# Kernel optimization log

Measured on AMD Instinct MI355X. Metric: run time of the kernel, lower is better.

The kernel has to match this reference:

```python
"""Hybrid bidirectional encoder block: parallel multi-scale pooling mixer and bidirectional RWKV-7 time mixer
merged by per-channel sigmoid gates, then a squared-ReLU MLP, then a final RMSNorm.

Inputs:  x_prompt (BATCH, SEQ, D_MODEL), x_sample (DEC_BATCH, DEC_SEQ, D_MODEL), per-layer weights stacked on a leading DEPTH axis.
Outputs: (y_prompt (BATCH, SEQ, D_MODEL), y_sample (DEC_BATCH, DEC_SEQ, D_MODEL)), both computed with the same weights.
"""
import jax, jax.numpy as jnp
from jax import lax
import numpy as np

D_MODEL = 1024
BATCH = 32
SEQ = 2048
DEPTH = 1
DEC_BATCH = 2
DEC_SEQ = 16384

POOL_GROUPS = 4
POOL_GROUP_DIM = 128
POOL_WIDTH = POOL_GROUPS * POOL_GROUP_DIM
POOL_WINDOWS = (2, 4, 8, 16)
HEAD_DIM = 64
N_HEADS = D_MODEL // HEAD_DIM
RWKV_WIDTH = N_HEADS * HEAD_DIM
DECAY_LORA = 64
AAA_LORA = 64
GATE_LORA = 128
D_FF = 4 * D_MODEL
N_BRANCHES = 2
RMS_EPS = 1e-6
GN_EPS = 64e-5
L2_EPS = 1e-12

COL_POOL = 0
COL_R = COL_POOL + POOL_WIDTH
COL_K = COL_R + RWKV_WIDTH
COL_V = COL_K + RWKV_WIDTH
COL_W = COL_V + RWKV_WIDTH
COL_A = COL_W + DECAY_LORA
COL_G = COL_A + AAA_LORA
COL_GATE = COL_G + GATE_LORA
IN_COLS = COL_GATE + N_BRANCHES * D_MODEL
SHIFT_WIDTH = COL_GATE - COL_R


def rms_norm(x, g):
    xf = x.astype(jnp.float32)
    y = xf * lax.rsqrt(jnp.mean(xf * xf, axis=-1, keepdims=True) + RMS_EPS)
    return (y * g.astype(jnp.float32)).astype(x.dtype)


def centred_shift_mix(z, mu_prev, mu_next):
    z_prev = jnp.pad(z, ((0, 0), (1, 0), (0, 0)))[:, :-1]
    z_next = jnp.pad(z, ((0, 0), (0, 1), (0, 0)))[:, 1:]
    return z + mu_prev * (z_prev - z) + mu_next * (z_next - z)


def multiscale_pool(u):
    B, S, _ = u.shape
    ug = u.reshape(B, S, POOL_GROUPS, POOL_GROUP_DIM).astype(jnp.float32)
    cs = jnp.concatenate([jnp.zeros((B, 1, POOL_GROUPS, POOL_GROUP_DIM), jnp.float32),
                          jnp.cumsum(ug, axis=1)], axis=1)
    t = np.arange(S)
    outs = []
    for gi, w in enumerate(POOL_WINDOWS):
        lo = np.maximum(t - w // 2, 0)
        hi = np.minimum(t + w // 2 - 1, S - 1)
        cnt = (hi - lo + 1).astype(np.float32)[None, :, None]
        csg = cs[:, :, gi]
        outs.append((csg[:, hi + 1] - csg[:, lo]) / cnt - ug[:, :, gi])
    return jnp.stack(outs, axis=2)


def wkv7_scan(r, k, v, w, kk, a, reverse):
    B, _, H, N = r.shape
    xs = tuple(jnp.moveaxis(t_, 1, 0) for t_ in (r, k, v, w, -kk, kk * a))

    def step(state, inp):
        r_t, k_t, v_t, w_t, a_t, b_t = inp
        sa = jnp.einsum('bhvk,bhk->bhv', state, a_t)
        state = (state * w_t[:, :, None, :] + sa[..., None] * b_t[:, :, None, :]
                 + v_t[..., None] * k_t[:, :, None, :])
        return state, jnp.einsum('bhvk,bhk->bhv', state, r_t)

    s0 = jnp.zeros((B, H, N, N), jnp.float32)
    _, ys = lax.scan(step, s0, xs, reverse=reverse)
    return jnp.moveaxis(ys, 0, 1)


def head_group_norm(y, w, b):
    mean = jnp.mean(y, axis=-1, keepdims=True)
    var = jnp.mean(jnp.square(y - mean), axis=-1, keepdims=True)
    return ((y - mean) * lax.rsqrt(var + GN_EPS) * w.reshape(N_HEADS, HEAD_DIM).astype(jnp.float32)
            + b.reshape(N_HEADS, HEAD_DIM).astype(jnp.float32))


def rwkv_branch(zr, zk, zv, zw, za, zg, k_k, k_a, r_k, w0_f, w_up_f, a0_f, a_up_f,
                w0_b, w_up_b, a0_b, a_up_b, g_up, ln_w, ln_b):
    B, S, _ = zr.shape
    heads = lambda t_: t_.astype(jnp.float32).reshape(B, S, N_HEADS, HEAD_DIM)
    r, k, v = heads(zr), heads(zk), heads(zv)
    kk = heads(zk * k_k)
    kk = kk / jnp.maximum(jnp.linalg.norm(kk, axis=-1, keepdims=True), L2_EPS)
    k_a_h = k_a.reshape(N_HEADS, HEAD_DIM).astype(jnp.float32)
    tw = jnp.tanh(zw)
    y_sum = jnp.zeros_like(r)
    k_sum = jnp.zeros_like(r)
    for w0, w_up, a0, a_up, rev in ((w0_f, w_up_f, a0_f, a_up_f, False),
                                    (w0_b, w_up_b, a0_b, a_up_b, True)):
        w_raw = (w0 + tw @ w_up).astype(jnp.float32)
        w = jnp.exp(-jnp.exp(-jax.nn.softplus(-w_raw) - 0.5))
        a = heads(jax.nn.sigmoid(a0 + za @ a_up))
        k_d = k * (1.0 + (a - 1.0) * k_a_h)
        y_sum = y_sum + wkv7_scan(r, k_d, v, heads(w), kk, a, rev)
        k_sum = k_sum + k_d
    y = head_group_norm(y_sum, ln_w, ln_b)
    y = y + jnp.sum(r * k_sum * r_k.astype(jnp.float32), axis=-1, keepdims=True) * v
    g = jax.nn.sigmoid(zg) @ g_up
    return (y.reshape(B, S, RWKV_WIDTH) * g.astype(jnp.float32)).astype(zr.dtype)


def encoder_layer(x, g_mix, w_in, b_gate, mu_prev, mu_next, pool_w, pool_scale, w_pool_br,
                  k_k, k_a, r_k, w0_f, w_up_f, a0_f, a_up_f, w0_b, w_up_b, a0_b, a_up_b,
                  g_up, ln_w, ln_b, w_rwkv_br, w_out, g_ffn, w_ff1, w_ff2):
    B, S, _ = x.shape
    xn = rms_norm(x, g_mix)
    z = xn @ w_in
    pooled = multiscale_pool(z[..., COL_POOL:COL_R])
    pooled = jnp.einsum('bsgc,gcd->bsgd', pooled, pool_w.astype(jnp.float32))
    pooled = (pooled.reshape(B, S, POOL_WIDTH) * pool_scale.astype(jnp.float32)).astype(x.dtype)
    pool_out = pooled @ w_pool_br
    zs = centred_shift_mix(z[..., COL_R:COL_GATE], mu_prev, mu_next)
    o = lambda c0, c1: zs[..., c0 - COL_R:c1 - COL_R]
    rw = rwkv_branch(o(COL_R, COL_K), o(COL_K, COL_V), o(COL_V, COL_W), o(COL_W, COL_A),
                     o(COL_A, COL_G), o(COL_G, COL_GATE), k_k, k_a, r_k, w0_f, w_up_f, a0_f, a_up_f,
                     w0_b, w_up_b, a0_b, a_up_b, g_up, ln_w, ln_b)
    rwkv_out = rw @ w_rwkv_br
    gates = jax.nn.sigmoid(z[..., COL_GATE:] + b_gate)
    merged = gates[..., :D_MODEL] * pool_out + gates[..., D_MODEL:] * rwkv_out
    x = x + merged @ w_out
    hn = rms_norm(x, g_ffn)
    return x + jnp.square(jax.nn.relu(hn @ w_ff1)) @ w_ff2


def setup_inputs(seed: int = 0) -> dict:
    key = jax.random.key(seed)
    ks = iter(jax.random.split(key, 40))
    nrm = lambda shape, scale: scale * jax.random.normal(next(ks), shape, jnp.float32)
    uni = lambda shape, lo, hi: jax.random.uniform(next(ks), shape, jnp.float32, lo, hi)
    L = DEPTH
    return {
        "x_prompt": nrm((BATCH, SEQ, D_MODEL), 1.0),
        "x_sample": nrm((DEC_BATCH, DEC_SEQ, D_MODEL), 1.0),
        "g_mix": 1.0 + nrm((L, D_MODEL), 0.05),
        "w_in": nrm((L, D_MODEL, IN_COLS), D_MODEL ** -0.5),
        "b_gate": nrm((L, N_BRANCHES * D_MODEL), 0.1),
        "mu_prev": uni((L, SHIFT_WIDTH), 0.1, 0.5),
        "mu_next": uni((L, SHIFT_WIDTH), 0.1, 0.5),
        "pool_w": nrm((L, POOL_GROUPS, POOL_GROUP_DIM, POOL_GROUP_DIM), POOL_GROUP_DIM ** -0.5),
        "pool_scale": 1.0 + nrm((L, POOL_WIDTH), 0.1),
        "w_pool_br": nrm((L, POOL_WIDTH, D_MODEL), POOL_WIDTH ** -0.5),
        "k_k": 0.85 + nrm((L, RWKV_WIDTH), 0.05),
        "k_a": 1.0 + nrm((L, RWKV_WIDTH), 0.05),
        "r_k": nrm((L, N_HEADS, HEAD_DIM), 0.1),
        "w0_f": uni((L, RWKV_WIDTH), -5.0, 1.0),
        "w_up_f": nrm((L, DECAY_LORA, RWKV_WIDTH), 0.5 * DECAY_LORA ** -0.5),
        "a0_f": nrm((L, RWKV_WIDTH), 0.5),
        "a_up_f": nrm((L, AAA_LORA, RWKV_WIDTH), 0.5 * AAA_LORA ** -0.5),
        "w0_b": uni((L, RWKV_WIDTH), -5.0, 1.0),
        "w_up_b": nrm((L, DECAY_LORA, RWKV_WIDTH), 0.5 * DECAY_LORA ** -0.5),
        "a0_b": nrm((L, RWKV_WIDTH), 0.5),
        "a_up_b": nrm((L, AAA_LORA, RWKV_WIDTH), 0.5 * AAA_LORA ** -0.5),
        "g_up": nrm((L, GATE_LORA, RWKV_WIDTH), GATE_LORA ** -0.5),
        "ln_w": 1.0 + nrm((L, RWKV_WIDTH), 0.05),
        "ln_b": nrm((L, RWKV_WIDTH), 0.02),
        "w_rwkv_br": nrm((L, RWKV_WIDTH, D_MODEL), RWKV_WIDTH ** -0.5),
        "w_out": nrm((L, D_MODEL, D_MODEL), D_MODEL ** -0.5),
        "g_ffn": 1.0 + nrm((L, D_MODEL), 0.05),
        "w_ff1": nrm((L, D_MODEL, D_FF), D_MODEL ** -0.5),
        "w_ff2": nrm((L, D_FF, D_MODEL), D_FF ** -0.5),
        "g_final": 1.0 + nrm((D_MODEL,), 0.05),
    }


def reference(x_prompt, x_sample, g_mix, w_in, b_gate, mu_prev, mu_next, pool_w, pool_scale,
              w_pool_br, k_k, k_a, r_k, w0_f, w_up_f, a0_f, a_up_f, w0_b, w_up_b, a0_b, a_up_b,
              g_up, ln_w, ln_b, w_rwkv_br, w_out, g_ffn, w_ff1, w_ff2, g_final):
    def trunk(x):
        for l in range(DEPTH):
            x = encoder_layer(x, g_mix[l], w_in[l], b_gate[l], mu_prev[l], mu_next[l], pool_w[l],
                              pool_scale[l], w_pool_br[l], k_k[l], k_a[l], r_k[l], w0_f[l], w_up_f[l],
                              a0_f[l], a_up_f[l], w0_b[l], w_up_b[l], a0_b[l], a_up_b[l], g_up[l],
                              ln_w[l], ln_b[l], w_rwkv_br[l], w_out[l], g_ffn[l], w_ff1[l], w_ff2[l])
        return rms_norm(x, g_final)

    y_prompt = trunk(x_prompt)
    y_sample = trunk(x_sample)
    return (y_prompt, y_sample)
```

## Files before the change

kernel.hip:

```cpp
#include <hip/hip_runtime.h>
#include <hip/hip_cooperative_groups.h>
#include <cstdio>
namespace cg = cooperative_groups;

#define LAS __attribute__((address_space(3)))
typedef unsigned short bf16_t;
typedef short bf16x8 __attribute__((ext_vector_type(8)));
typedef float f32x4 __attribute__((ext_vector_type(4)));
typedef float f32x2 __attribute__((ext_vector_type(2)));
typedef unsigned u32x4 __attribute__((ext_vector_type(4)));
typedef unsigned u32x2 __attribute__((ext_vector_type(2)));

constexpr int T_TOK = 98304, DM = 1024, TP = 65536;
constexpr int ZLD = 3840;
constexpr int COL_R = 512, COL_K = 1536, COL_V = 2560, COL_W = 3584, COL_A = 3648, COL_G = 3712;
constexpr size_t MiB = 1ull << 20;
constexpr size_t OFF_WIN = 0, OFF_WEFF = 12 * MiB, OFF_WRBR = 13 * MiB, OFF_WOUT = 15 * MiB, OFF_WFF1 = 17 * MiB, OFF_WFF2 = 25 * MiB, OFF_WG = 33 * MiB;
constexpr size_t OFF_ROWSQ = 34 * MiB, OFF_ROWSQ2 = 34 * MiB + 512 * 1024, OFF_QUEUE = 35 * MiB, OFF_BONUS = 36 * MiB;
constexpr size_t OFF_R1 = 48 * MiB, OFF_Z = 240 * MiB;
constexpr size_t OFF_POOLED = OFF_R1, OFF_SG = OFF_R1 + 96 * MiB, OFF_XN2 = OFF_Z, OFF_GATES = OFF_Z + 192 * MiB, OFF_MERGED = OFF_Z + 576 * MiB;
constexpr size_t OFF_X1B = OFF_R1, OFF_X1 = OFF_Z, OFF_HLO = OFF_Z + 384 * MiB;
constexpr size_t U_BYTES = (size_t)T_TOK * 1024 * 2;
constexpr int N_ITEMS = 64 + 1024;

struct Params {
    const float *x_prompt, *x_sample, *g_mix, *w_in, *b_gate, *mu_prev, *mu_next, *pool_w, *pool_scale, *w_pool_br, *k_k, *k_a, *r_k,
        *w0_f, *w_up_f, *a0_f, *a_up_f, *w0_b, *w_up_b, *a0_b, *a_up_b, *g_up, *ln_w, *ln_b, *w_rwkv_br, *w_out, *g_ffn, *w_ff1, *w_ff2, *g_final;
    float* out; unsigned char* ws;
};

__device__ __forceinline__ float bf_lo(unsigned w) { return __uint_as_float(w << 16); }
__device__ __forceinline__ float bf_hi(unsigned w) { return __uint_as_float(w & 0xFFFF0000u); }
__device__ __forceinline__ unsigned pk_bf16(float lo, float hi) { unsigned r; asm("v_cvt_pk_bf16_f32 %0, %1, %2" : "=v"(r) : "v"(lo), "v"(hi)); return r; }
__device__ __forceinline__ float sigmoidf_(float x) { return 1.0f / (1.0f + __expf(-x)); }
template <int CTRL> __device__ __forceinline__ float dppf(float x) { return __int_as_float(__builtin_amdgcn_update_dpp(0, __float_as_int(x), CTRL, 0xF, 0xF, true)); }
__device__ __forceinline__ float red4(float x) { x += dppf<0xB1>(x); x += dppf<0x4E>(x); return x; }
__device__ __forceinline__ float red8(float x) { x = red4(x); x += dppf<0x141>(x); return x; }
__device__ __forceinline__ float red16(float x) { x = red8(x); x += dppf<0x140>(x); return x; }
__device__ __forceinline__ int opaque_tid() { int t = threadIdx.x; asm volatile("" : "+v"(t)); return t; }
__device__ __forceinline__ const float* xrow(const Params& p, int t) { return t < TP ? p.x_prompt + (size_t)t * DM : p.x_sample + (size_t)(t - TP) * DM; }
__device__ __forceinline__ void seq_of(int t, int& base, int& len) { if (t < TP) { base = t & ~2047; len = 2048; } else { base = TP + ((t - TP) & ~16383); len = 16384; } }

namespace pg8 {
constexpr int BM = 256, BK = 64, HALF = 128, HTB = HALF * BK * 2, STAGE_BYTES = 8 * HTB, NXCD = 8, WGM = 8;
__device__ __forceinline__ int lds_byte(int r, int c) { const int st = (r >> 4) * 2 + (c >> 5), rr = r & 15, cc = c & 31, ob = rr * 64 + cc * 2; return st * 1024 + (ob ^ (((ob >> 9) & 1) << 5)); }
__device__ __forceinline__ void stage_rc(int b, int& R, int& C) { const int st = b / 1024, sb = b % 1024, swz = sb ^ (((sb >> 9) & 1) << 5); R = (st >> 1) * 16 + swz / 64; C = (st & 1) * 32 + (swz % 64) / 2; }
__device__ __forceinline__ int perm32(int rho) { const int n = rho >> 4, i = rho & 15; return 8 * (i >> 2) + 4 * n + (i & 3); }
struct Unit { int pm, pn; };
struct Gemm { const bf16_t* A; const bf16_t* Bt; int M, N, K, lda, ldb; };
struct StaticOrder {
    int nM, nN, nwg, G, c;
    __device__ void init(int M, int N, int G_, int c_) { nM = M / BM; nN = N / BM; nwg = nM * nN; G = G_; c = c_; }
    __device__ bool next(int i, Unit& u) const {
        const long L = (long)i * G + c; if (L >= nwg) return false;
        int wgid = (int)L; { const int q = nwg / NXCD, r = nwg % NXCD, xcd = wgid % NXCD, off = wgid / NXCD; wgid = (xcd < r ? xcd * (q + 1) : r * (q + 1) + (xcd - r) * q) + off; }
        const int nig = WGM * nN, gid = wgid / nig, fm = gid * WGM, gsz = (nM - fm) < WGM ? (nM - fm) : WGM;
        u.pm = fm + ((wgid % nig) % gsz); u.pn = (wgid % nig) / gsz; return true;
    }
};

template <class Epi>
__device__ __forceinline__ void gemm_phase(LAS unsigned char* lds, const Gemm g, const StaticOrder& S, const Epi& E) {
    int tid = threadIdx.x; asm volatile("" : "+v"(tid));
    const int wid = __builtin_amdgcn_readfirstlane(tid >> 6), lane = tid & 63, wr = wid >> 2, wc = wid & 3, fr = lane & 15, fq = lane >> 4;
    const int K = g.K, nt = K / BK;
    unsigned voffA[2], voffB[2];
#pragma unroll
    for (int i = 0; i < 2; ++i) { int R, C; stage_rc(tid * 16 + i * 8192, R, C); const int Rb = (R & ~31) + perm32(R & 31);
        voffA[i] = (unsigned)(R * g.lda + C) * 2u; voffB[i] = (unsigned)(Rb * g.ldb + C) * 2u; }
    const size_t kstep = (size_t)(BK * 2);
    const size_t hstepA = (size_t)HALF * g.lda * 2, hstepB = (size_t)HALF * g.ldb * 2;
    const size_t tstepA = 2 * hstepA, tstepB = 2 * hstepB;
    const unsigned ldsw = (unsigned)wid * 1024u;
    const int aoff = lds_byte(wr * 64 + fr, fq * 8), boff = lds_byte(wc * 32 + fr, fq * 8);
#define PG8_SA(b, h) (((b) * 2 + (h)) * HTB)
#define PG8_SB(b, h) ((4 + (b) * 2 + (h)) * HTB)
#define PG8_STAGE(bufoff, gbase, voff) do { _Pragma("unroll") for (int _i = 0; _i < 2; ++_i) \
        __builtin_amdgcn_global_load_lds((const unsigned*)((const char*)(gbase) + (voff)[_i]), (LAS unsigned*)(lds + (bufoff) + ldsw + _i * 8192), 16, 0, 0); } while (0)
#define PG8_LDA(dst, b, h) do { _Pragma("unroll") for (int m = 0; m < 4; ++m) _Pragma("unroll") for (int k = 0; k < 2; ++k) dst[m][k] = *(const LAS bf16x8*)(lds + PG8_SA(b, h) + aoff + m * 2048 + k * 1024); } while (0)
#define PG8_LDB(dst, b, h) do { _Pragma("unroll") for (int n = 0; n < 2; ++n) _Pragma("unroll") for (int k = 0; k < 2; ++k) dst[n][k] = *(const LAS bf16x8*)(lds + PG8_SB(b, h) + boff + n * 2048 + k * 1024); } while (0)
#define PG8_MMA(ai, bj, At, Bt) do { __builtin_amdgcn_s_setprio(1); _Pragma("unroll") for (int m = 0; m < 4; ++m) _Pragma("unroll") for (int n = 0; n < 2; ++n) _Pragma("unroll") for (int k = 0; k < 2; ++k) \
        acc[ai][bj][m][n] = __builtin_amdgcn_mfma_f32_16x16x32_bf16(Bt[n][k], At[m][k], acc[ai][bj][m][n], 0, 0, 0); __builtin_amdgcn_s_setprio(0); } while (0)
#define PG8_WAIT_V(n) asm volatile("s_waitcnt vmcnt(" #n ")" ::: "memory")
#define PG8_WAIT_L(n) asm volatile("s_waitcnt lgkmcnt(" #n ")" ::: "memory")
#define PG8_BAR __builtin_amdgcn_s_barrier()
#define PG8_SCHED __builtin_amdgcn_sched_barrier(0)
    Unit cur, nxt; int ui = 0;
    if (!S.next(0, cur)) return;
    f32x4 acc[2][2][4][2];
#pragma unroll
    for (int a = 0; a < 2; ++a)
#pragma unroll
        for (int b = 0; b < 2; ++b)
#pragma unroll
            for (int m = 0; m < 4; ++m)
#pragma unroll
                for (int n = 0; n < 2; ++n) acc[a][b][m][n] = (f32x4){0.f, 0.f, 0.f, 0.f};
    bf16x8 At[4][2], B0[2][2], B1[2][2];
    const char* cA = (const char*)g.A + (size_t)cur.pm * tstepA; const char* cB = (const char*)g.Bt + (size_t)cur.pn * tstepB;
    PG8_STAGE(PG8_SB(0, 0), cB, voffB); PG8_STAGE(PG8_SA(0, 0), cA, voffA); PG8_STAGE(PG8_SB(0, 1), cB + hstepB, voffB); PG8_STAGE(PG8_SA(0, 1), cA + hstepA, voffA);
    if (wr == 1) PG8_BAR;
    PG8_WAIT_V(4); PG8_BAR;
    PG8_STAGE(PG8_SB(1, 0), cB + kstep, voffB); PG8_STAGE(PG8_SA(1, 0), cA + kstep, voffA); PG8_STAGE(PG8_SB(1, 1), cB + hstepB + kstep, voffB);
    PG8_WAIT_V(6); PG8_BAR;
    for (;;) {
        const bool has_next = S.next(ui + 1, nxt);
// ... 92 lines not shown
        for (int j = 0; j < 4; ++j) ss += a[j] * a[j] + b[j] * b[j]; }
        ss += __shfl_xor(ss, 16); ss += __shfl_xor(ss, 32); if (fq == 0) atomicAdd(rowsq + row, ss); } }
};
struct EpiFF1 {
    bf16_t* Hlo; bf16_t* Hhi; const float* rowsq;
    __device__ __forceinline__ void operator()(EPI_ACC) const { bf16_t* H = u.pn < 8 ? Hlo : Hhi; const int cshift = u.pn < 8 ? 0 : 2048;
        EPI_LOOP_BEGIN const float rinv = rsqrtf(rowsq[row] * (1.0f / 1024.0f) + 1e-6f); EPI_BJ f32x4 a, b;
#pragma unroll
        for (int j = 0; j < 4; ++j) { float t0 = fmaxf(v0[j] * rinv, 0.f), t1 = fmaxf(v1[j] * rinv, 0.f); a[j] = t0 * t0; b[j] = t1 * t1; }
        *(u32x4*)(H + (size_t)row * 2048 + (col - cshift)) = pack8(a, b); } } }
};
struct EpiAddInPlace {
    float* X;
    __device__ __forceinline__ void operator()(EPI_ACC) const { EPI_LOOP_BEGIN EPI_BJ f32x4* ptr = (f32x4*)(X + (size_t)row * 1024 + col); ptr[0] = ptr[0] + v0; ptr[1] = ptr[1] + v1; } } }
};
struct EpiFinal {
    float* X; float* rowsq;
    __device__ __forceinline__ void operator()(EPI_ACC) const { EPI_LOOP_BEGIN float ss = 0.f; EPI_BJ f32x4* ptr = (f32x4*)(X + (size_t)row * 1024 + col); const f32x4 a = ptr[0] + v0, b = ptr[1] + v1; ptr[0] = a; ptr[1] = b;
#pragma unroll
        for (int j = 0; j < 4; ++j) ss += a[j] * a[j] + b[j] * b[j]; }
        ss += __shfl_xor(ss, 16); ss += __shfl_xor(ss, 32); if (fq == 0) atomicAdd(rowsq + row, ss); } }
};

template <class Epi>
__device__ __forceinline__ void run_gemm(unsigned char* shm, const bf16_t* A, int lda, const bf16_t* Bt, int ldb, int N, int K, const Epi& E) {
    pg8::Gemm g; g.A = A; g.Bt = Bt; g.M = T_TOK; g.N = N; g.K = K; g.lda = lda; g.ldb = ldb;
    pg8::StaticOrder S; S.init(T_TOK, N, (int)gridDim.x, (int)blockIdx.x);
    pg8::gemm_phase<Epi>((LAS unsigned char*)shm, g, S, E);
}

__device__ void transpose_cvt(unsigned char* shm, const float* src, int K, int N, bf16_t* dst, int ldd, const float* kscale) {
    float* tile = (float*)shm;
    const int tid = opaque_tid(), ntk = K / 64, ntn = N / 64;
    for (int t = blockIdx.x; t < ntk * ntn; t += gridDim.x) {
        const int tk = t / ntn, tn = t % ntn;
#pragma unroll
        for (int i = 0; i < 8; ++i) { const int kl = (tid >> 6) + 8 * i, nl = tid & 63; const int k = tk * 64 + kl;
            tile[kl * 65 + nl] = src[(size_t)k * N + tn * 64 + nl] * (kscale ? kscale[k] : 1.0f); }
        __syncthreads();
#pragma unroll
        for (int i = 0; i < 8; ++i) { const int nl = (tid >> 6) + 8 * i, kl = tid & 63;
            const unsigned w = pk_bf16(tile[kl * 65 + nl], 0.f); dst[(size_t)(tn * 64 + nl) * ldd + tk * 64 + kl] = (bf16_t)(w & 0xFFFFu); }
        __syncthreads();
    }
}

__device__ void rmsnorm_rows(const Params& p, const float* g, bf16_t* dst) {
    const int tidx = opaque_tid(); const int lane = tidx & 63, wave = (blockIdx.x * blockDim.x + tidx) >> 6, nw = (gridDim.x * blockDim.x) >> 6;
    f32x4 gv[4];
#pragma unroll
    for (int i = 0; i < 4; ++i) gv[i] = *(const f32x4*)(g + lane * 4 + 256 * i);
    for (int t = wave; t < T_TOK; t += nw) {
        const float* xr = xrow(p, t); f32x4 v[4]; float ss = 0.f;
#pragma unroll
        for (int i = 0; i < 4; ++i) { v[i] = *(const f32x4*)(xr + lane * 4 + 256 * i); ss += v[i][0] * v[i][0] + v[i][1] * v[i][1] + v[i][2] * v[i][2] + v[i][3] * v[i][3]; }
#pragma unroll
        for (int o = 1; o < 64; o <<= 1) ss += __shfl_xor(ss, o);
        const float rinv = rsqrtf(ss * (1.0f / 1024.0f) + 1e-6f);
#pragma unroll
        for (int i = 0; i < 4; ++i) { u32x2 w; w.x = pk_bf16(v[i][0] * rinv * gv[i][0], v[i][1] * rinv * gv[i][1]); w.y = pk_bf16(v[i][2] * rinv * gv[i][2], v[i][3] * rinv * gv[i][3]);
            *(u32x2*)(dst + (size_t)t * 1024 + lane * 4 + 256 * i) = w; }
    }
}

__device__ void prep_phase(const Params& p, unsigned char* shm) {
    unsigned char* ws = p.ws;
    const int gtid = blockIdx.x * blockDim.x + opaque_tid(), gn = gridDim.x * blockDim.x;
    for (int i = gtid; i < T_TOK; i += gn) { ((float*)(ws + OFF_ROWSQ))[i] = 0.f; ((float*)(ws + OFF_ROWSQ2))[i] = 0.f; }
    if (gtid < 64) ((unsigned*)(ws + OFF_QUEUE))[gtid] = 0u;
    transpose_cvt(shm, p.w_in, 1024, 5888, (bf16_t*)(ws + OFF_WIN), 1024, nullptr);
    transpose_cvt(shm, p.w_rwkv_br, 1024, 1024, (bf16_t*)(ws + OFF_WRBR), 1024, nullptr);
    transpose_cvt(shm, p.w_out, 1024, 1024, (bf16_t*)(ws + OFF_WOUT), 1024, nullptr);
    transpose_cvt(shm, p.w_ff1, 1024, 4096, (bf16_t*)(ws + OFF_WFF1), 1024, p.g_ffn);
    transpose_cvt(shm, p.w_ff2, 4096, 1024, (bf16_t*)(ws + OFF_WFF2), 4096, nullptr);
    transpose_cvt(shm, p.g_up, 128, 1024, (bf16_t*)(ws + OFF_WG), 256, nullptr);
    { bf16_t* wg = (bf16_t*)(ws + OFF_WG); for (int i = gtid; i < 1024 * 128; i += gn) wg[(size_t)(i >> 7) * 256 + 128 + (i & 127)] = 0; }
    { bf16_t* we = (bf16_t*)(ws + OFF_WEFF);
      for (int i = gtid; i < 512 * 1024; i += gn) { const int k = i >> 10, n = i & 1023, gI = k >> 7; const float* pw = p.pool_w + (size_t)k * 128; float acc = 0.f;
          for (int d = 0; d < 128; ++d) acc += pw[d] * p.pool_scale[gI * 128 + d] * p.w_pool_br[(size_t)(gI * 128 + d) * 1024 + n];
          we[(size_t)n * 512 + k] = (bf16_t)(pk_bf16(acc, 0.f) & 0xFFFFu); } }
    rmsnorm_rows(p, p.g_mix, (bf16_t*)(ws + OFF_R1));
}

__device__ void scan_phase(const Params& p, unsigned char* shm) {
    float* sW = (float*)shm; float* sAV = sW + 2048; float* sBV = sW + 4096; float* sKD = sW + 6144; float* sWR = sW + 8192; float* sR = sW + 10240; float* sV = sW + 12288; float* sY = sW + 14336;
    float* sBK = sW + 16384;
    bf16_t* sTW = (bf16_t*)(sW + 16384 + 64);
    bf16_t* sZA = sTW + 32 * 72;
    int* sItem = (int*)(sZA + 32 * 72);
    int tid = threadIdx.x; asm volatile("" : "+v"(tid));
    const int lane = tid & 63, wv = tid >> 6;
    const bf16_t* zall = (const bf16_t*)(p.ws + OFF_Z);
    unsigned* queue = (unsigned*)(p.ws + OFF_QUEUE);
    const int tokA = tid >> 4, q = tid & 15;
    const int rowS = wv * 8 + (lane >> 3), gS = lane & 7;
    for (;;) {
        if (tid == 0) *sItem = (int)atomicAdd(queue, 1u);
        __syncthreads();
        const int item = *sItem;
        __syncthreads();
        if (item >= N_ITEMS) break;
        int tbase, L, h, dir;
        if (item < 64) { tbase = TP + (item >> 5) * 16384; L = 16384; h = (item >> 1) & 15; dir = item & 1; }
        else { const int j = item - 64; tbase = (j >> 5) * 2048; L = 2048; h = (j >> 1) & 15; dir = j & 1; }
        const int NC = L / 32;
        bf16_t* ybuf = (bf16_t*)p.out + (dir ? (size_t)T_TOK * 1024 : 0);
        float* bonus = (float*)(p.ws + OFF_BONUS) + (dir ? (size_t)T_TOK * 16 : 0);
        const float* w_up = dir ? p.w_up_b : p.w_up_f; const float* a_up = dir ? p.a_up_b : p.a_up_f;
        const float* w0 = dir ? p.w0_b : p.w0_f; const float* a0 = dir ? p.a0_b : p.a0_f;
        const int mat = wv >> 2, cbk = wv & 3, colB = cbk * 16 + (lane & 15), quad = lane >> 4;
        bf16x8 bfrag[2];
        { const float* up = mat ? a_up : w_up;
#pragma unroll
          for (int kb = 0; kb < 2; ++kb) { float f[8];
#pragma unroll
              for (int j = 0; j < 8; ++j) f[j] = up[(size_t)(kb * 32 + quad * 8 + j) * 1024 + h * 64 + colB];
              u32x4 w; w.x = pk_bf16(f[0], f[1]); w.y = pk_bf16(f[2], f[3]); w.z = pk_bf16(f[4], f[5]); w.w = pk_bf16(f[6], f[7]); bfrag[kb] = __builtin_bit_cast(bf16x8, w); } }
        const float c0B = (mat ? a0 : w0)[h * 64 + colB];
        const float kaB = p.k_a[h * 64 + colB];
        const f32x4 rk4 = *(const f32x4*)(p.r_k + h * 64 + 4 * q);
        const f32x4 kk4c = *(const f32x4*)(p.k_k + h * 64 + 4 * q);
        f32x2 s[4];
#pragma unroll
        for (int j = 0; j < 4; ++j) s[j] = (f32x2){0.f, 0.f};
        for (int ci = 0; ci < NC; ++ci) {
            const int t0 = tbase + 32 * (dir ? NC - 1 - ci : ci);
            { const int t = t0 + tokA; const bool hasPrev = t > tbase, hasNext = t < tbase + L - 1;
              const bf16_t* zr = zall + (size_t)t * ZLD;
              float zs[5][4];
#pragma unroll
              for (int gi = 0; gi < 5; ++gi) {
                  const int col = (gi == 0 ? COL_R + h * 64 : gi == 1 ? COL_K + h * 64 : gi == 2 ? COL_V + h * 64 : gi == 3 ? COL_W : COL_A) + 4 * q;
                  const u32x2 zc = *(const u32x2*)(zr + col);
                  u32x2 zp = (u32x2){0u, 0u}, zn = (u32x2){0u, 0u};
                  if (hasPrev) zp = *(const u32x2*)(zr - ZLD + col);
                  if (hasNext) zn = *(const u32x2*)(zr + ZLD + col);
                  const f32x4 mp = *(const f32x4*)(p.mu_prev + col - COL_R), mn = *(const f32x4*)(p.mu_next + col - COL_R);
                  const float c[4] = {bf_lo(zc.x), bf_hi(zc.x), bf_lo(zc.y), bf_hi(zc.y)}, pv[4] = {bf_lo(zp.x), bf_hi(zp.x), bf_lo(zp.y), bf_hi(zp.y)}, nx[4] = {bf_lo(zn.x), bf_hi(zn.x), bf_lo(zn.y), bf_hi(zn.y)};
#pragma unroll
                  for (int j = 0; j < 4; ++j) zs[gi][j] = c[j] + mp[j] * (pv[j] - c[j]) + mn[j] * (nx[j] - c[j]);
              }
              *(f32x4*)(sR + tokA * 64 + 4 * q) = (f32x4){zs[0][0], zs[0][1], zs[0][2], zs[0][3]};
              *(f32x4*)(sKD + tokA * 64 + 4 * q) = (f32x4){zs[1][0], zs[1][1], zs[1][2], zs[1][3]};
              *(f32x4*)(sV + tokA * 64 + 4 * q) = (f32x4){zs[2][0], zs[2][1], zs[2][2], zs[2][3]};
              float kk[4], ss = 0.f;
#pragma unroll
              for (int j = 0; j < 4; ++j) { kk[j] = zs[1][j] * kk4c[j]; ss += kk[j] * kk[j]; }
              ss = red16(ss);
              const float inv = -1.0f / fmaxf(sqrtf(ss), 1e-12f);
              *(f32x4*)(sAV + tokA * 64 + 4 * q) = (f32x4){kk[0] * inv, kk[1] * inv, kk[2] * inv, kk[3] * inv};
              float tw[4];
#pragma unroll
              for (int j = 0; j < 4; ++j) tw[j] = 1.0f - 2.0f / (1.0f + __expf(2.0f * zs[3][j]));
              u32x2 w; w.x = pk_bf16(tw[0], tw[1]); w.y = pk_bf16(tw[2], tw[3]); *(u32x2*)(sTW + tokA * 72 + 4 * q) = w;
              w.x = pk_bf16(zs[4][0], zs[4][1]); w.y = pk_bf16(zs[4][2], zs[4][3]); *(u32x2*)(sZA + tokA * 72 + 4 * q) = w;
            }
            __syncthreads();
            { const bf16_t* sX = mat ? sZA : sTW;
#pragma unroll
              for (int rb = 0; rb < 2; ++rb) {
                  f32x4 acc = (f32x4){0.f, 0.f, 0.f, 0.f};
#pragma unroll
                  for (int kb = 0; kb < 2; ++kb) { const bf16x8 af = *(const bf16x8*)(sX + (rb * 16 + (lane & 15)) * 72 + kb * 32 + quad * 8);
                      acc = __builtin_amdgcn_mfma_f32_16x16x32_bf16(af, bfrag[kb], acc, 0, 0, 0); }
#pragma unroll
                  for (int j = 0; j < 4; ++j) { const int idx = (rb * 16 + quad * 4 + j) * 64 + colB; const float pre = c0B + acc[j];
                      if (mat == 0) { const float w = __expf(-0.6065306597f * sigmoidf_(pre)); sW[idx] = w; sWR[idx] = w * sR[idx]; }
                      else { const float a = sigmoidf_(pre); const float k = sKD[idx]; sKD[idx] = k * (1.0f + (a - 1.0f) * kaB); sBV[idx] = -sAV[idx] * a; } }
              } }
            __syncthreads();
            { const f32x4 r4 = *(const f32x4*)(sR + tokA * 64 + 4 * q), b4 = *(const f32x4*)(sBV + tokA * 64 + 4 * q), k4 = *(const f32x4*)(sKD + tokA * 64 + 4 * q);
              float br = 0.f, kr = 0.f, cb = 0.f;
#pragma unroll
              for (int j = 0; j < 4; ++j) { br += b4[j] * r4[j]; kr += k4[j] * r4[j]; cb += r4[j] * k4[j] * rk4[j]; }
              br = red16(br); kr = red16(kr); cb = red16(cb);
              if (q == 0) { sBK[tokA * 2] = br; sBK[tokA * 2 + 1] = kr; bonus[(size_t)(t0 + tokA) * 16 + h] = cb; } }
            __syncthreads();
#pragma unroll 4
            for (int i = 0; i < 32; ++i) {
                const int tk = dir ? 31 - i : i; const int o = tk * 64 + 4 * gS;
                const f32x4 wl = *(const f32x4*)(sW + o), wh = *(const f32x4*)(sW + o + 32);
                const f32x4 al = *(const f32x4*)(sAV + o), ah = *(const f32x4*)(sAV + o + 32);
                const f32x4 bl = *(const f32x4*)(sBV + o), bh = *(const f32x4*)(sBV + o + 32);
                const f32x4 kl = *(const f32x4*)(sKD + o), kh = *(const f32x4*)(sKD + o + 32);
                const f32x4 ql = *(const f32x4*)(sWR + o), qh = *(const f32x4*)(sWR + o + 32);
                const float v = sV[tk * 64 + rowS]; const f32x2 bk = *(const f32x2*)(sBK + tk * 2);
                f32x2 sa2 = s[0] * (f32x2){al[0], al[1]}; sa2 = __builtin_elementwise_fma(s[1], (f32x2){al[2], al[3]}, sa2);
                sa2 = __builtin_elementwise_fma(s[2], (f32x2){ah[0], ah[1]}, sa2); sa2 = __builtin_elementwise_fma(s[3], (f32x2){ah[2], ah[3]}, sa2);
                f32x2 yp2 = s[0] * (f32x2){ql[0], ql[1]}; yp2 = __builtin_elementwise_fma(s[1], (f32x2){ql[2], ql[3]}, yp2);
                yp2 = __builtin_elementwise_fma(s[2], (f32x2){qh[0], qh[1]}, yp2); yp2 = __builtin_elementwise_fma(s[3], (f32x2){qh[2], qh[3]}, yp2);
                const float sa = red8(sa2.x + sa2.y), yp = red8(yp2.x + yp2.y);
                const f32x2 vv = (f32x2){v, v}, sasa = (f32x2){sa, sa};
                s[0] = __builtin_elementwise_fma(s[0], (f32x2){wl[0], wl[1]}, __builtin_elementwise_fma(sasa, (f32x2){bl[0], bl[1]}, vv * (f32x2){kl[0], kl[1]}));
                s[1] = __builtin_elementwise_fma(s[1], (f32x2){wl[2], wl[3]}, __builtin_elementwise_fma(sasa, (f32x2){bl[2], bl[3]}, vv * (f32x2){kl[2], kl[3]}));
                s[2] = __builtin_elementwise_fma(s[2], (f32x2){wh[0], wh[1]}, __builtin_elementwise_fma(sasa, (f32x2){bh[0], bh[1]}, vv * (f32x2){kh[0], kh[1]}));
                s[3] = __builtin_elementwise_fma(s[3], (f32x2){wh[2], wh[3]}, __builtin_elementwise_fma(sasa, (f32x2){bh[2], bh[3]}, vv * (f32x2){kh[2], kh[3]}));
                const float y = yp + sa * bk.x + v * bk.y;
                if (gS == 0) sY[tk * 64 + rowS] = y;
            }
            __syncthreads();
            { const f32x4 y4 = *(const f32x4*)(sY + tokA * 64 + 4 * q); u32x2 w; w.x = pk_bf16(y4[0], y4[1]); w.y = pk_bf16(y4[2], y4[3]);
              *(u32x2*)(ybuf + (size_t)(t0 + tokA) * 1024 + h * 64 + 4 * q) = w; }
        }
    }
}

__device__ void mix_phase(const Params& p) {
    const int tidx = opaque_tid(); const int lane = tidx & 63, wave = (blockIdx.x * blockDim.x + tidx) >> 6, nw = (gridDim.x * blockDim.x) >> 6;
    const bf16_t* zall = (const bf16_t*)(p.ws + OFF_Z);
    bf16_t* yf = (bf16_t*)p.out; const bf16_t* yb = (const bf16_t*)p.out + (size_t)T_TOK * 1024;
    const float* bonus_f = (const float*)(p.ws + OFF_BONUS); const float* bonus_b = bonus_f + (size_t)T_TOK * 16;
    bf16_t* pooled = (bf16_t*)(p.ws + OFF_POOLED); bf16_t* sg = (bf16_t*)(p.ws + OFF_SG);
    const int hL = lane >> 2;
    for (int t = wave; t < T_TOK; t += nw) {
        int tbase, L; seq_of(t, tbase, L); const int pos = t - tbase; const bool hasPrev = pos > 0, hasNext = pos < L - 1;
        const bf16_t* zr = zall + (size_t)t * ZLD;
        { const int c0 = lane * 16; float y[16];
          { const u32x4 a0 = *(const u32x4*)(yf + (size_t)t * 1024 + c0), a1 = *(const u32x4*)(yf + (size_t)t * 1024 + c0 + 8);
            const u32x4 b0 = *(const u32x4*)(yb + (size_t)t * 1024 + c0), b1 = *(const u32x4*)(yb + (size_t)t * 1024 + c0 + 8);
            f32x4 fa, fb, ga, gb; unpack8(a0, fa, fb); unpack8(b0, ga, gb);
#pragma unroll
            for (int j = 0; j < 4; ++j) { y[j] = fa[j] + ga[j]; y[4 + j] = fb[j] + gb[j]; }
            unpack8(a1, fa, fb); unpack8(b1, ga, gb);
#pragma unroll
            for (int j = 0; j < 4; ++j) { y[8 + j] = fa[j] + ga[j]; y[12 + j] = fb[j] + gb[j]; } }
          float sm = 0.f;
#pragma unroll
          for (int j = 0; j < 16; ++j) sm += y[j];
          const float mean = red4(sm) * (1.0f / 64.0f); float vs = 0.f;
#pragma unroll
          for (int j = 0; j < 16; ++j) { const float d = y[j] - mean; vs += d * d; }
          const float rstd = rsqrtf(red4(vs) * (1.0f / 64.0f) + 64e-5f);
          const float bon = bonus_f[(size_t)t * 16 + hL] + bonus_b[(size_t)t * 16 + hL];
          float vv[16];
          { const bf16_t* zc = zr + COL_V + c0;
            u32x4 c_[2], p_[2], n_[2];
#pragma unroll
            for (int i = 0; i < 2; ++i) { c_[i] = *(const u32x4*)(zc + 8 * i); p_[i] = hasPrev ? *(const u32x4*)(zc - ZLD + 8 * i) : (u32x4){0u, 0u, 0u, 0u}; n_[i] = hasNext ? *(const u32x4*)(zc + ZLD + 8 * i) : (u32x4){0u, 0u, 0u, 0u}; }
#pragma unroll
            for (int i = 0; i < 2; ++i) { f32x4 ca, cb, pa, pb, na, nb; unpack8(c_[i], ca, cb); unpack8(p_[i], pa, pb); unpack8(n_[i], na, nb);
                const float* mp = p.mu_prev + (COL_V - COL_R) + c0 + 8 * i; const float* mn = p.mu_next + (COL_V - COL_R) + c0 + 8 * i;
                const f32x4 mp0 = *(const f32x4*)mp, mp1 = *(const f32x4*)(mp + 4), mn0 = *(const f32x4*)mn, mn1 = *(const f32x4*)(mn + 4);
#pragma unroll
                for (int j = 0; j < 4; ++j) { vv[8 * i + j] = ca[j] + mp0[j] * (pa[j] - ca[j]) + mn0[j] * (na[j] - ca[j]); vv[8 * i + 4 + j] = cb[j] + mp1[j] * (pb[j] - cb[j]) + mn1[j] * (nb[j] - cb[j]); } } }
          float o[16];
#pragma unroll
          for (int i = 0; i < 4; ++i) { const f32x4 lw = *(const f32x4*)(p.ln_w + c0 + 4 * i), lb = *(const f32x4*)(p.ln_b + c0 + 4 * i);
#pragma unroll
              for (int j = 0; j < 4; ++j) o[4 * i + j] = (y[4 * i + j] - mean) * rstd * lw[j] + lb[j] + bon * vv[4 * i + j]; }
          u32x4 w0, w1; w0.x = pk_bf16(o[0], o[1]); w0.y = pk_bf16(o[2], o[3]); w0.z = pk_bf16(o[4], o[5]); w0.w = pk_bf16(o[6], o[7]);
          w1.x = pk_bf16(o[8], o[9]); w1.y = pk_bf16(o[10], o[11]); w1.z = pk_bf16(o[12], o[13]); w1.w = pk_bf16(o[14], o[15]);
          *(u32x4*)(yf + (size_t)t * 1024 + c0) = w0; *(u32x4*)(yf + (size_t)t * 1024 + c0 + 8) = w1; }
        { const int c = 2 * lane; const bf16_t* zc = zr + COL_G + c; const unsigned wc_ = *(const unsigned*)zc; const unsigned wp = hasPrev ? *(const unsigned*)(zc - ZLD) : 0u, wn = hasNext ? *(const unsigned*)(zc + ZLD) : 0u;
          const float mp0 = p.mu_prev[COL_G - COL_R + c], mp1 = p.mu_prev[COL_G - COL_R + c + 1], mn0 = p.mu_next[COL_G - COL_R + c], mn1 = p.mu_next[COL_G - COL_R + c + 1];
          const float c0v = bf_lo(wc_), c1v = bf_hi(wc_);
          const float z0 = c0v + mp0 * (bf_lo(wp) - c0v) + mn0 * (bf_lo(wn) - c0v), z1 = c1v + mp1 * (bf_hi(wp) - c1v) + mn1 * (bf_hi(wn) - c1v);
          *(unsigned*)(sg + (size_t)t * 256 + c) = pk_bf16(sigmoidf_(z0), sigmoidf_(z1)); *(unsigned*)(sg + (size_t)t * 256 + 128 + c) = 0u; }
        { const int c = lane * 8, gi = lane >> 4, w = 2 << gi; const int lo = max(pos - (w >> 1), 0), hi = min(pos + (w >> 1) - 1, L - 1);
          float sum[8];
#pragma unroll
          for (int j = 0; j < 8; ++j) sum[j] = 0.f;
          for (int r = lo; r <= hi; ++r) { f32x4 a, b; unpack8(*(const u32x4*)(zall + (size_t)(tbase + r) * ZLD + c), a, b);
#pragma unroll
              for (int j = 0; j < 4; ++j) { sum[j] += a[j]; sum[4 + j] += b[j]; } }
          const float icnt = 1.0f / (float)(hi - lo + 1); f32x4 a, b; unpack8(*(const u32x4*)(zr + c), a, b); f32x4 oa, ob;
#pragma unroll
          for (int j = 0; j < 4; ++j) { oa[j] = sum[j] * icnt - a[j]; ob[j] = sum[4 + j] * icnt - b[j]; }
          *(u32x4*)(pooled + (size_t)t * 512 + c) = pack8(oa, ob); }
    }
}

__device__ void final_phase(const Params& p) {
    const int tidx = opaque_tid(); const int lane = tidx & 63, wave = (blockIdx.x * blockDim.x + tidx) >> 6, nw = (gridDim.x * blockDim.x) >> 6;
    const float* x2 = (const float*)(p.ws + OFF_X1); const float* rowsq2 = (const float*)(p.ws + OFF_ROWSQ2);
    f32x4 gv[4];
#pragma unroll
    for (int i = 0; i < 4; ++i) gv[i] = *(const f32x4*)(p.g_final + lane * 4 + 256 * i);
    for (int t = wave; t < T_TOK; t += nw) {
        const float rinv = rsqrtf(rowsq2[t] * (1.0f / 1024.0f) + 1e-6f);
#pragma unroll
        for (int i = 0; i < 4; ++i) { const f32x4 v = *(const f32x4*)(x2 + (size_t)t * 1024 + lane * 4 + 256 * i); *(f32x4*)(p.out + (size_t)t * 1024 + lane * 4 + 256 * i) = v * rinv * gv[i]; }
    }
}

__global__ void __launch_bounds__(512, 2) fwd_megakernel(Params p) {
    extern __shared__ __attribute__((aligned(16))) unsigned char shm[];
// ... 49 lines not shown
```

Measured before the change: 11.85 ms.

## Split long-sequence scan heads across two blocks and prefetch next chunk loads

Each long-sequence (16384) scan item is now split into two work items, each owning half of the 64 state rows, with 16 lanes per row instead of 8. Every block still recomputes the full chunk preprocessing, and only half 0 writes the bonus term. The split is meant to shorten the critical path of the 64 long serial scans that otherwise dominate the tail of the work queue. The z loads for the next chunk are also issued ahead of time into registers, and __syncthreads is replaced by a lighter LDS wait plus s_barrier. The cost is duplicated preprocessing work and deeper reductions for the split items.

```diff
diff --git a/kernel.hip b/kernel.hip
--- a/kernel.hip
+++ b/kernel.hip
@@ -21,7 +21,6 @@
 constexpr size_t OFF_POOLED = OFF_R1, OFF_SG = OFF_R1 + 96 * MiB, OFF_XN2 = OFF_Z, OFF_GATES = OFF_Z + 192 * MiB, OFF_MERGED = OFF_Z + 576 * MiB;
 constexpr size_t OFF_X1B = OFF_R1, OFF_X1 = OFF_Z, OFF_HLO = OFF_Z + 384 * MiB;
 constexpr size_t U_BYTES = (size_t)T_TOK * 1024 * 2;
-constexpr int N_ITEMS = 64 + 1024;
 
 struct Params {
     const float *x_prompt, *x_sample, *g_mix, *w_in, *b_gate, *mu_prev, *mu_next, *pool_w, *pool_scale, *w_pool_br, *k_k, *k_a, *r_k,
@@ -280,109 +279,111 @@
     rmsnorm_rows(p, p.g_mix, (bf16_t*)(ws + OFF_R1));
 }
 
-__device__ void scan_phase(const Params& p, unsigned char* shm) {
+#define LDS_BAR() do { asm volatile("s_waitcnt lgkmcnt(0)" ::: "memory"); __builtin_amdgcn_s_barrier(); asm volatile("" ::: "memory"); } while (0)
+constexpr int N_SAMPLE_ITEMS = 128, N_ITEMS = N_SAMPLE_ITEMS + 1024;
+
+template <int LPR>
+__device__ __forceinline__ void scan_item(const Params& p, unsigned char* shm, const int tid, const int tbase, const int L, const int h, const int dir, const int half) {
+    constexpr int EC = 64 / LPR, RPW = 64 / LPR, NS = EC / 2;
     float* sW = (float*)shm; float* sAV = sW + 2048; float* sBV = sW + 4096; float* sKD = sW + 6144; float* sWR = sW + 8192; float* sR = sW + 10240; float* sV = sW + 12288; float* sY = sW + 14336;
     float* sBK = sW + 16384;
     bf16_t* sTW = (bf16_t*)(sW + 16384 + 64);
     bf16_t* sZA = sTW + 32 * 72;
-    int* sItem = (int*)(sZA + 32 * 72);
-    int tid = threadIdx.x; asm volatile("" : "+v"(tid));
     const int lane = tid & 63, wv = tid >> 6;
     const bf16_t* zall = (const bf16_t*)(p.ws + OFF_Z);
-    unsigned* queue = (unsigned*)(p.ws + OFF_QUEUE);
     const int tokA = tid >> 4, q = tid & 15;
-    const int rowS = wv * 8 + (lane >> 3), gS = lane & 7;
-    for (;;) {
-        if (tid == 0) *sItem = (int)atomicAdd(queue, 1u);
-        __syncthreads();
-        const int item = *sItem;
-        __syncthreads();
-        if (item >= N_ITEMS) break;
-        int tbase, L, h, dir;
-        if (item < 64) { tbase = TP + (item >> 5) * 16384; L = 16384; h = (item >> 1) & 15; dir = item & 1; }
-        else { const int j = item - 64; tbase = (j >> 5) * 2048; L = 2048; h = (j >> 1) & 15; dir = j & 1; }
-        const int NC = L / 32;
-        bf16_t* ybuf = (bf16_t*)p.out + (dir ? (size_t)T_TOK * 1024 : 0);
-        float* bonus = (float*)(p.ws + OFF_BONUS) + (dir ? (size_t)T_TOK * 16 : 0);
-        const float* w_up = dir ? p.w_up_b : p.w_up_f; const float* a_up = dir ? p.a_up_b : p.a_up_f;
-        const float* w0 = dir ? p.w0_b : p.w0_f; const float* a0 = dir ? p.a0_b : p.a0_f;
-        const int mat = wv >> 2, cbk = wv & 3, colB = cbk * 16 + (lane & 15), quad = lane >> 4;
-        bf16x8 bfrag[2];
-        { const float* up = mat ? a_up : w_up;
-#pragma unroll
-          for (int kb = 0; kb < 2; ++kb) { float f[8];
-#pragma unroll
-              for (int j = 0; j < 8; ++j) f[j] = up[(size_t)(kb * 32 + quad * 8 + j) * 1024 + h * 64 + colB];
-              u32x4 w; w.x = pk_bf16(f[0], f[1]); w.y = pk_bf16(f[2], f[3]); w.z = pk_bf16(f[4], f[5]); w.w = pk_bf16(f[6], f[7]); bfrag[kb] = __builtin_bit_cast(bf16x8, w); } }
-        const float c0B = (mat ? a0 : w0)[h * 64 + colB];
-        const float kaB = p.k_a[h * 64 + colB];
-        const f32x4 rk4 = *(const f32x4*)(p.r_k + h * 64 + 4 * q);
-        const f32x4 kk4c = *(const f32x4*)(p.k_k + h * 64 + 4 * q);
-        f32x2 s[4];
-#pragma unroll
-        for (int j = 0; j < 4; ++j) s[j] = (f32x2){0.f, 0.f};
-        for (int ci = 0; ci < NC; ++ci) {
-            const int t0 = tbase + 32 * (dir ? NC - 1 - ci : ci);
-            { const int t = t0 + tokA; const bool hasPrev = t > tbase, hasNext = t < tbase + L - 1;
-              const bf16_t* zr = zall + (size_t)t * ZLD;
-              float zs[5][4];
-#pragma unroll
-              for (int gi = 0; gi < 5; ++gi) {
-                  const int col = (gi == 0 ? COL_R + h * 64 : gi == 1 ? COL_K + h * 64 : gi == 2 ? COL_V + h * 64 : gi == 3 ? COL_W : COL_A) + 4 * q;
-                  const u32x2 zc = *(const u32x2*)(zr + col);
-                  u32x2 zp = (u32x2){0u, 0u}, zn = (u32x2){0u, 0u};
-                  if (hasPrev) zp = *(const u32x2*)(zr - ZLD + col);
-                  if (hasNext) zn = *(const u32x2*)(zr + ZLD + col);
-                  const f32x4 mp = *(const f32x4*)(p.mu_prev + col - COL_R), mn = *(const f32x4*)(p.mu_next + col - COL_R);
-                  const float c[4] = {bf_lo(zc.x), bf_hi(zc.x), bf_lo(zc.y), bf_hi(zc.y)}, pv[4] = {bf_lo(zp.x), bf_hi(zp.x), bf_lo(zp.y), bf_hi(zp.y)}, nx[4] = {bf_lo(zn.x), bf_hi(zn.x), bf_lo(zn.y), bf_hi(zn.y)};
-#pragma unroll
-                  for (int j = 0; j < 4; ++j) zs[gi][j] = c[j] + mp[j] * (pv[j] - c[j]) + mn[j] * (nx[j] - c[j]);
-              }
-              *(f32x4*)(sR + tokA * 64 + 4 * q) = (f32x4){zs[0][0], zs[0][1], zs[0][2], zs[0][3]};
-              *(f32x4*)(sKD + tokA * 64 + 4 * q) = (f32x4){zs[1][0], zs[1][1], zs[1][2], zs[1][3]};
-              *(f32x4*)(sV + tokA * 64 + 4 * q) = (f32x4){zs[2][0], zs[2][1], zs[2][2], zs[2][3]};
-              float kk[4], ss = 0.f;
-#pragma unroll
-              for (int j = 0; j < 4; ++j) { kk[j] = zs[1][j] * kk4c[j]; ss += kk[j] * kk[j]; }
-              ss = red16(ss);
-              const float inv = -1.0f / fmaxf(sqrtf(ss), 1e-12f);
-              *(f32x4*)(sAV + tokA * 64 + 4 * q) = (f32x4){kk[0] * inv, kk[1] * inv, kk[2] * inv, kk[3] * inv};
-              float tw[4];
-#pragma unroll
-              for (int j = 0; j < 4; ++j) tw[j] = 1.0f - 2.0f / (1.0f + __expf(2.0f * zs[3][j]));
-              u32x2 w; w.x = pk_bf16(tw[0], tw[1]); w.y = pk_bf16(tw[2], tw[3]); *(u32x2*)(sTW + tokA * 72 + 4 * q) = w;
-              w.x = pk_bf16(zs[4][0], zs[4][1]); w.y = pk_bf16(zs[4][2], zs[4][3]); *(u32x2*)(sZA + tokA * 72 + 4 * q) = w;
-            }
-            __syncthreads();
-            { const bf16_t* sX = mat ? sZA : sTW;
-#pragma unroll
-              for (int rb = 0; rb < 2; ++rb) {
-                  f32x4 acc = (f32x4){0.f, 0.f, 0.f, 0.f};
-#pragma unroll
-                  for (int kb = 0; kb < 2; ++kb) { const bf16x8 af = *(const bf16x8*)(sX + (rb * 16 + (lane & 15)) * 72 + kb * 32 + quad * 8);
-                      acc = __builtin_amdgcn_mfma_f32_16x16x32_bf16(af, bfrag[kb], acc, 0, 0, 0); }
-#pragma unroll
-                  for (int j = 0; j < 4; ++j) { const int idx = (rb * 16 + quad * 4 + j) * 64 + colB; const float pre = c0B + acc[j];
-                      if (mat == 0) { const float w = __expf(-0.6065306597f * sigmoidf_(pre)); sW[idx] = w; sWR[idx] = w * sR[idx]; }
-                      else { const float a = sigmoidf_(pre); const float k = sKD[idx]; sKD[idx] = k * (1.0f + (a - 1.0f) * kaB); sBV[idx] = -sAV[idx] * a; } }
-              } }
-            __syncthreads();
-            { const f32x4 r4 = *(const f32x4*)(sR + tokA * 64 + 4 * q), b4 = *(const f32x4*)(sBV + tokA * 64 + 4 * q), k4 = *(const f32x4*)(sKD + tokA * 64 + 4 * q);
-              float br = 0.f, kr = 0.f, cb = 0.f;
-#pragma unroll
-              for (int j = 0; j < 4; ++j) { br += b4[j] * r4[j]; kr += k4[j] * r4[j]; cb += r4[j] * k4[j] * rk4[j]; }
-              br = red16(br); kr = red16(kr); cb = red16(cb);
-              if (q == 0) { sBK[tokA * 2] = br; sBK[tokA * 2 + 1] = kr; bonus[(size_t)(t0 + tokA) * 16 + h] = cb; } }
-            __syncthreads();
+    const int rowS = (LPR == 16 ? half * 32 : 0) + wv * RPW + lane / LPR, gS = lane % LPR;
+    const int NC = L / 32;
+    bf16_t* ybuf = (bf16_t*)p.out + (dir ? (size_t)T_TOK * 1024 : 0);
+    float* bonus = (float*)(p.ws + OFF_BONUS) + (dir ? (size_t)T_TOK * 16 : 0);
+    const float* w_up = dir ? p.w_up_b : p.w_up_f; const float* a_up = dir ? p.a_up_b : p.a_up_f;
+    const float* w0 = dir ? p.w0_b : p.w0_f; const float* a0 = dir ? p.a0_b : p.a0_f;
+    const int mat = wv >> 2, cbk = wv & 3, colB = cbk * 16 + (lane & 15), quad = lane >> 4;
+    bf16x8 bfrag[2];
+    { const float* up = mat ? a_up : w_up;
+#pragma unroll
+      for (int kb = 0; kb < 2; ++kb) { float f[8];
+#pragma unroll
+          for (int j = 0; j < 8; ++j) f[j] = up[(size_t)(kb * 32 + quad * 8 + j) * 1024 + h * 64 + colB];
+          u32x4 w; w.x = pk_bf16(f[0], f[1]); w.y = pk_bf16(f[2], f[3]); w.z = pk_bf16(f[4], f[5]); w.w = pk_bf16(f[6], f[7]); bfrag[kb] = __builtin_bit_cast(bf16x8, w); } }
+    const float c0B = (mat ? a0 : w0)[h * 64 + colB];
+    const float kaB = p.k_a[h * 64 + colB];
+    const f32x4 rk4 = *(const f32x4*)(p.r_k + h * 64 + 4 * q);
+    const f32x4 kk4c = *(const f32x4*)(p.k_k + h * 64 + 4 * q);
+    f32x4 mpv[5], mnv[5]; int colz[5];
+#pragma unroll
+    for (int gi = 0; gi < 5; ++gi) { colz[gi] = (gi == 0 ? COL_R + h * 64 : gi == 1 ? COL_K + h * 64 : gi == 2 ? COL_V + h * 64 : gi == 3 ? COL_W : COL_A) + 4 * q;
+        mpv[gi] = *(const f32x4*)(p.mu_prev + colz[gi] - COL_R); mnv[gi] = *(const f32x4*)(p.mu_next + colz[gi] - COL_R); }
+    f32x2 s[NS];
+#pragma unroll
+    for (int j = 0; j < NS; ++j) s[j] = (f32x2){0.f, 0.f};
+    u32x2 zc[5], zp[5], zn[5];
+    auto load_chunk = [&](int ci) {
+        const int t = tbase + 32 * (dir ? NC - 1 - ci : ci) + tokA; const bool hasPrev = t > tbase, hasNext = t < tbase + L - 1;
+        const bf16_t* zr = zall + (size_t)t * ZLD;
+#pragma unroll
+        for (int gi = 0; gi < 5; ++gi) { zc[gi] = *(const u32x2*)(zr + colz[gi]); zp[gi] = (u32x2){0u, 0u}; zn[gi] = (u32x2){0u, 0u};
+            if (hasPrev) zp[gi] = *(const u32x2*)(zr - ZLD + colz[gi]);
+            if (hasNext) zn[gi] = *(const u32x2*)(zr + ZLD + colz[gi]); }
+    };
+    load_chunk(0);
+    for (int ci = 0; ci < NC; ++ci) {
+        const int t0 = tbase + 32 * (dir ? NC - 1 - ci : ci);
+        { float zs[5][4];
+#pragma unroll
+          for (int gi = 0; gi < 5; ++gi) {
+              const float c[4] = {bf_lo(zc[gi].x), bf_hi(zc[gi].x), bf_lo(zc[gi].y), bf_hi(zc[gi].y)}, pv[4] = {bf_lo(zp[gi].x), bf_hi(zp[gi].x), bf_lo(zp[gi].y), bf_hi(zp[gi].y)}, nx[4] = {bf_lo(zn[gi].x), bf_hi(zn[gi].x), bf_lo(zn[gi].y), bf_hi(zn[gi].y)};
+#pragma unroll
+              for (int j = 0; j < 4; ++j) zs[gi][j] = c[j] + mpv[gi][j] * (pv[j] - c[j]) + mnv[gi][j] * (nx[j] - c[j]);
+          }
+          if (ci + 1 < NC) load_chunk(ci + 1);
+          *(f32x4*)(sR + tokA * 64 + 4 * q) = (f32x4){zs[0][0], zs[0][1], zs[0][2], zs[0][3]};
+          *(f32x4*)(sKD + tokA * 64 + 4 * q) = (f32x4){zs[1][0], zs[1][1], zs[1][2], zs[1][3]};
+          *(f32x4*)(sV + tokA * 64 + 4 * q) = (f32x4){zs[2][0], zs[2][1], zs[2][2], zs[2][3]};
+          float kk[4], ss = 0.f;
+#pragma unroll
+          for (int j = 0; j < 4; ++j) { kk[j] = zs[1][j] * kk4c[j]; ss += kk[j] * kk[j]; }
+          ss = red16(ss);
+          const float inv = -1.0f / fmaxf(sqrtf(ss), 1e-12f);
+          *(f32x4*)(sAV + tokA * 64 + 4 * q) = (f32x4){kk[0] * inv, kk[1] * inv, kk[2] * inv, kk[3] * inv};
+          float tw[4];
+#pragma unroll
+          for (int j = 0; j < 4; ++j) tw[j] = 1.0f - 2.0f / (1.0f + __expf(2.0f * zs[3][j]));
+          u32x2 w; w.x = pk_bf16(tw[0], tw[1]); w.y = pk_bf16(tw[2], tw[3]); *(u32x2*)(sTW + tokA * 72 + 4 * q) = w;
+          w.x = pk_bf16(zs[4][0], zs[4][1]); w.y = pk_bf16(zs[4][2], zs[4][3]); *(u32x2*)(sZA + tokA * 72 + 4 * q) = w;
+        }
+        LDS_BAR();
+        { const bf16_t* sX = mat ? sZA : sTW;
+#pragma unroll
+          for (int rb = 0; rb < 2; ++rb) {
+              f32x4 acc = (f32x4){0.f, 0.f, 0.f, 0.f};
+#pragma unroll
+              for (int kb = 0; kb < 2; ++kb) { const bf16x8 af = *(const bf16x8*)(sX + (rb * 16 + (lane & 15)) * 72 + kb * 32 + quad * 8);
+                  acc = __builtin_amdgcn_mfma_f32_16x16x32_bf16(af, bfrag[kb], acc, 0, 0, 0); }
+#pragma unroll
+              for (int j = 0; j < 4; ++j) { const int idx = (rb * 16 + quad * 4 + j) * 64 + colB; const float pre = c0B + acc[j];
+                  if (mat == 0) { const float w = __expf(-0.6065306597f * sigmoidf_(pre)); sW[idx] = w; sWR[idx] = w * sR[idx]; }
+                  else { const float a = sigmoidf_(pre); const float k = sKD[idx]; sKD[idx] = k * (1.0f + (a - 1.0f) * kaB); sBV[idx] = -sAV[idx] * a; } }
+          } }
+        LDS_BAR();
+        { const f32x4 r4 = *(const f32x4*)(sR + tokA * 64 + 4 * q), b4 = *(const f32x4*)(sBV + tokA * 64 + 4 * q), k4 = *(const f32x4*)(sKD + tokA * 64 + 4 * q);
+          float br = 0.f, kr = 0.f, cb = 0.f;
+#pragma unroll
+          for (int j = 0; j < 4; ++j) { br += b4[j] * r4[j]; kr += k4[j] * r4[j]; cb += r4[j] * k4[j] * rk4[j]; }
+          br = red16(br); kr = red16(kr); cb = red16(cb);
+          if (q == 0) { sBK[tokA * 2] = br; sBK[tokA * 2 + 1] = kr; if (half == 0) bonus[(size_t)(t0 + tokA) * 16 + h] = cb; } }
+        LDS_BAR();
 #pragma unroll 4
-            for (int i = 0; i < 32; ++i) {
-                const int tk = dir ? 31 - i : i; const int o = tk * 64 + 4 * gS;
+        for (int i = 0; i < 32; ++i) {
+            const int tk = dir ? 31 - i : i; const int o = tk * 64 + 4 * gS;
+            const float v = sV[tk * 64 + rowS]; const f32x2 bk = *(const f32x2*)(sBK + tk * 2);
+            float y;
+            if constexpr (LPR == 8) {
                 const f32x4 wl = *(const f32x4*)(sW + o), wh = *(const f32x4*)(sW + o + 32);
                 const f32x4 al = *(const f32x4*)(sAV + o), ah = *(const f32x4*)(sAV + o + 32);
                 const f32x4 bl = *(const f32x4*)(sBV + o), bh = *(const f32x4*)(sBV + o + 32);
                 const f32x4 kl = *(const f32x4*)(sKD + o), kh = *(const f32x4*)(sKD + o + 32);
                 const f32x4 ql = *(const f32x4*)(sWR + o), qh = *(const f32x4*)(sWR + o + 32);
-                const float v = sV[tk * 64 + rowS]; const f32x2 bk = *(const f32x2*)(sBK + tk * 2);
                 f32x2 sa2 = s[0] * (f32x2){al[0], al[1]}; sa2 = __builtin_elementwise_fma(s[1], (f32x2){al[2], al[3]}, sa2);
                 sa2 = __builtin_elementwise_fma(s[2], (f32x2){ah[0], ah[1]}, sa2); sa2 = __builtin_elementwise_fma(s[3], (f32x2){ah[2], ah[3]}, sa2);
                 f32x2 yp2 = s[0] * (f32x2){ql[0], ql[1]}; yp2 = __builtin_elementwise_fma(s[1], (f32x2){ql[2], ql[3]}, yp2);
@@ -393,13 +394,41 @@
                 s[1] = __builtin_elementwise_fma(s[1], (f32x2){wl[2], wl[3]}, __builtin_elementwise_fma(sasa, (f32x2){bl[2], bl[3]}, vv * (f32x2){kl[2], kl[3]}));
                 s[2] = __builtin_elementwise_fma(s[2], (f32x2){wh[0], wh[1]}, __builtin_elementwise_fma(sasa, (f32x2){bh[0], bh[1]}, vv * (f32x2){kh[0], kh[1]}));
                 s[3] = __builtin_elementwise_fma(s[3], (f32x2){wh[2], wh[3]}, __builtin_elementwise_fma(sasa, (f32x2){bh[2], bh[3]}, vv * (f32x2){kh[2], kh[3]}));
-                const float y = yp + sa * bk.x + v * bk.y;
-                if (gS == 0) sY[tk * 64 + rowS] = y;
+                y = yp + sa * bk.x + v * bk.y;
+            } else {
+                const f32x4 wl = *(const f32x4*)(sW + o), al = *(const f32x4*)(sAV + o), bl = *(const f32x4*)(sBV + o), kl = *(const f32x4*)(sKD + o), ql = *(const f32x4*)(sWR + o);
+                f32x2 sa2 = s[0] * (f32x2){al[0], al[1]}; sa2 = __builtin_elementwise_fma(s[1], (f32x2){al[2], al[3]}, sa2);
+                f32x2 yp2 = s[0] * (f32x2){ql[0], ql[1]}; yp2 = __builtin_elementwise_fma(s[1], (f32x2){ql[2], ql[3]}, yp2);
+                const float sa = red16(sa2.x + sa2.y), yp = red16(yp2.x + yp2.y);
+                const f32x2 vv = (f32x2){v, v}, sasa = (f32x2){sa, sa};
+                s[0] = __builtin_elementwise_fma(s[0], (f32x2){wl[0], wl[1]}, __builtin_elementwise_fma(sasa, (f32x2){bl[0], bl[1]}, vv * (f32x2){kl[0], kl[1]}));
+                s[1] = __builtin_elementwise_fma(s[1], (f32x2){wl[2], wl[3]}, __builtin_elementwise_fma(sasa, (f32x2){bl[2], bl[3]}, vv * (f32x2){kl[2], kl[3]}));
+                y = yp + sa * bk.x + v * bk.y;
             }
-            __syncthreads();
-            { const f32x4 y4 = *(const f32x4*)(sY + tokA * 64 + 4 * q); u32x2 w; w.x = pk_bf16(y4[0], y4[1]); w.y = pk_bf16(y4[2], y4[3]);
-              *(u32x2*)(ybuf + (size_t)(t0 + tokA) * 1024 + h * 64 + 4 * q) = w; }
+            if (gS == 0) sY[tk * 64 + rowS] = y;
         }
+        LDS_BAR();
+        if (LPR == 8 || (q >> 3) == half) { const f32x4 y4 = *(const f32x4*)(sY + tokA * 64 + 4 * q); u32x2 w; w.x = pk_bf16(y4[0], y4[1]); w.y = pk_bf16(y4[2], y4[3]);
+          *(u32x2*)(ybuf + (size_t)(t0 + tokA) * 1024 + h * 64 + 4 * q) = w; }
+    }
+}
+
+__device__ void scan_phase(const Params& p, unsigned char* shm) {
+    int* sItem = (int*)(shm + 80 * 1024);
+    const int tid = opaque_tid();
+    unsigned* queue = (unsigned*)(p.ws + OFF_QUEUE);
+    for (;;) {
+        if (tid == 0) *sItem = (int)atomicAdd(queue, 1u);
+        __syncthreads();
+        const int item = *sItem;
+        __syncthreads();
+        if (item >= N_ITEMS) break;
+        if (item < N_SAMPLE_ITEMS) {
+            const int half = item & 1, j = item >> 1;
+            scan_item<16>(p, shm, tid, TP + (j >> 5) * 16384, 16384, (j >> 1) & 15, j & 1, half);
+        } else { const int j = item - N_SAMPLE_ITEMS;
+            scan_item<8>(p, shm, tid, (j >> 5) * 2048, 2048, (j >> 1) & 15, j & 1, 0); }
+        __syncthreads();
     }
 }
 
```

Measured after the change: 11.09 ms. 1.07x faster.
